# Kernel tuning notes

Measured on AMD Instinct MI355X. Metric: run time of the kernel, lower is better.

## Reference

```python
"""One inference step (DEPTH=2 layers) of a YOCO-style hybrid streaming encoder.

Layer pattern: the first DEPTH//2 layers use a multi-scale causal pooling mixer (PoolFormer style),
the remaining layers use forgetting attention (FoX style) that reads ONE shared K/V / log-forget set
produced from the residual stream after the last pooling layer (including its SwiGLU FFN).
Every sub-layer is pre-RMSNorm + residual; attention uses per-head RMS QK-norm.

Inputs:
  x_prompt   (BATCH, SEQ, D_MODEL)              first SEQ frames of BATCH new streams (positions 0..SEQ-1)
  x_sample   (DEC_BATCH, DEC_SEQ, D_MODEL)      next frames of running streams (positions PAST_LEN..)
  state_pool (N_A_LAYERS, DEC_BATCH, POOL_HIST, D_MODEL)  last 15 normed pooling-input rows per pooling layer
  cache_k    (DEC_BATCH, PAST_LEN, N_HEADS, HEAD_DIM)     shared (QK-normed) keys of cached frames
  cache_v    (DEC_BATCH, PAST_LEN, N_HEADS, HEAD_DIM)     shared values of cached frames
  cache_logf (DEC_BATCH, PAST_LEN, N_HEADS)               per-row, per-head log forget values
  weights (see setup_inputs)

Returns the tuple
  (y_prompt        (BATCH, SEQ, D_MODEL),
   y_sample        (DEC_BATCH, DEC_SEQ, D_MODEL),
   pool_state_p    (N_A_LAYERS, BATCH, POOL_HIST, D_MODEL),
   pool_state_s    (N_A_LAYERS, DEC_BATCH, POOL_HIST, D_MODEL),
   k_prompt        (BATCH, SEQ, N_HEADS, HEAD_DIM),
   v_prompt        (BATCH, SEQ, N_HEADS, HEAD_DIM),
   logf_prompt     (BATCH, SEQ, N_HEADS),
   k_sample        (DEC_BATCH, DEC_SEQ, N_HEADS, HEAD_DIM),
   v_sample        (DEC_BATCH, DEC_SEQ, N_HEADS, HEAD_DIM),
   logf_sample     (DEC_BATCH, DEC_SEQ, N_HEADS))
"""
import jax, jax.numpy as jnp
from jax import lax

D_MODEL = 1024
BATCH = 16
SEQ = 4096
DEPTH = 2
DEC_BATCH = 16
DEC_SEQ = 64
PAST_LEN = 1024

N_A_LAYERS = DEPTH // 2
N_B_LAYERS = DEPTH - N_A_LAYERS
POOL_WINDOWS = (2, 4, 8, 16)
N_POOL_GROUPS = len(POOL_WINDOWS)
POOL_GROUP_WIDTH = D_MODEL // N_POOL_GROUPS
POOL_HIST = max(POOL_WINDOWS) - 1
HEAD_DIM = 64
N_HEADS = D_MODEL // HEAD_DIM
ATTN_WIDTH = N_HEADS * HEAD_DIM
D_FF = -(-8 * D_MODEL // (3 * 256)) * 256
Q_BLOCK = 128
RMS_EPS = 1e-6
NEG_INF = -1e30
FORGET_BIAS_INIT = 2.0


def rms_norm(x, g):
    xf = x.astype(jnp.float32)
    y = xf * lax.rsqrt(jnp.mean(xf * xf, axis=-1, keepdims=True) + RMS_EPS)
    return (y * g.astype(jnp.float32)).astype(x.dtype)


def swiglu_ffn(h, w_gate, w_up, w_down):
    return (jax.nn.silu(h @ w_gate) * (h @ w_up)) @ w_down


def pool_mixer(h, prev, pos0, w_groups, scale):
    '''h: (B,S,D) normed input; prev: (B,POOL_HIST,D) preceding normed rows (zeros if none).
    Group g: trailing mean over POOL_WINDOWS[g] frames (count of available frames) minus the frame,
    then per-group linear map; finally per-channel scale. Returns (out, new_state).'''
    S = h.shape[1]
    ext = jnp.concatenate([prev.astype(h.dtype), h], axis=1)
    cs = jnp.cumsum(ext.astype(jnp.float32), axis=1)
    cs = jnp.pad(cs, ((0, 0), (1, 0), (0, 0)))
    end = cs[:, POOL_HIST + 1:POOL_HIST + 1 + S]
    pos = pos0 + jnp.arange(S, dtype=jnp.int32)
    hf = h.astype(jnp.float32)
    outs = []
    for g, w in enumerate(POOL_WINDOWS):
        sl = slice(g * POOL_GROUP_WIDTH, (g + 1) * POOL_GROUP_WIDTH)
        start = cs[:, POOL_HIST + 1 - w:POOL_HIST + 1 - w + S, sl]
        cnt = jnp.minimum(pos + 1, w).astype(jnp.float32)[None, :, None]
        pooled = (end[..., sl] - start) / cnt - hf[..., sl]
        outs.append(jnp.einsum('bsc,cd->bsd', pooled, w_groups[g].astype(jnp.float32)))
    out = jnp.concatenate(outs, axis=-1) * scale.astype(jnp.float32)
    return out.astype(h.dtype), ext[:, -POOL_HIST:]


def shared_kv(x, g_kv, w_k, w_v, w_f, b_f, g_knorm):
    '''Shared key/value side of every forgetting-attention layer.'''
    B, S, _ = x.shape
    h = rms_norm(x, g_kv)
    k = rms_norm((h @ w_k).reshape(B, S, N_HEADS, HEAD_DIM), g_knorm)
    v = (h @ w_v).reshape(B, S, N_HEADS, HEAD_DIM)
    logf = jax.nn.log_sigmoid((h @ w_f + b_f).astype(jnp.float32))
    return k, v, logf


def fox_attend(q, dq, k, dk, v, q_pos, k_pos):
    '''q (B,Tq,H,Dh), dq (B,Tq,H) cumulative log-forget at queries; k,v (B,Tk,H,Dh), dk (B,Tk,H).
    logit[t,s] = q.k/sqrt(Dh) + (D[t] - D[s]) for s <= t.'''
    s = jnp.einsum('bqhd,bkhd->bhqk', q.astype(jnp.float32), k.astype(jnp.float32)) * (HEAD_DIM ** -0.5)
    s = s + (jnp.transpose(dq, (0, 2, 1))[..., :, None] - jnp.transpose(dk, (0, 2, 1))[..., None, :])
    mask = k_pos[None, :] <= q_pos[:, None]
    p = jax.nn.softmax(jnp.where(mask, s, NEG_INF), axis=-1)
    return jnp.einsum('bhqk,bkhd->bqhd', p, v.astype(jnp.float32))


def fox_prompt(q, k, v, logf):
    '''Full-sequence forgetting attention swept in Q_BLOCK-query blocks.'''
    B, S, H, Dh = q.shape
    d = jnp.cumsum(logf.astype(jnp.float32), axis=1)
    nblk = S // Q_BLOCK
    qb = q.reshape(B, nblk, Q_BLOCK, H, Dh).transpose(1, 0, 2, 3, 4)
    dqb = d.reshape(B, nblk, Q_BLOCK, H).transpose(1, 0, 2, 3)
    starts = jnp.arange(nblk, dtype=jnp.int32) * Q_BLOCK
    k_pos = jnp.arange(S, dtype=jnp.int32)

    def one_block(args):
        qi, dqi, st = args
        return fox_attend(qi, dqi, k, d, v, st + jnp.arange(Q_BLOCK, dtype=jnp.int32), k_pos)

    o = lax.map(one_block, (qb, dqb, starts))
    return o.transpose(1, 0, 2, 3, 4).reshape(B, S, H * Dh)


def fox_sample(q, k_all, v_all, logf_all, past):
    B, T, H, Dh = q.shape
    d = jnp.cumsum(logf_all.astype(jnp.float32), axis=1)
    k_pos = jnp.arange(past + T, dtype=jnp.int32)
    q_pos = past + jnp.arange(T, dtype=jnp.int32)
    o = fox_attend(q, d[:, past:], k_all, d, v_all, q_pos, k_pos)
    return o.reshape(B, T, H * Dh)


def setup_inputs(seed: int = 0) -> dict:
    key = jax.random.key(seed)
    ks = jax.random.split(key, 24)

    def nrm(k, shape, s):
        return jax.random.normal(k, shape, jnp.float32) * s

    return {
        'x_prompt': nrm(ks[0], (BATCH, SEQ, D_MODEL), 1.0),
        'x_sample': nrm(ks[1], (DEC_BATCH, DEC_SEQ, D_MODEL), 1.0),
        'state_pool': nrm(ks[2], (N_A_LAYERS, DEC_BATCH, POOL_HIST, D_MODEL), 1.0),
        'cache_k': nrm(ks[3], (DEC_BATCH, PAST_LEN, N_HEADS, HEAD_DIM), 1.0),
        'cache_v': nrm(ks[4], (DEC_BATCH, PAST_LEN, N_HEADS, HEAD_DIM), 1.0),
        'cache_logf': jax.nn.log_sigmoid(FORGET_BIAS_INIT + nrm(ks[5], (DEC_BATCH, PAST_LEN, N_HEADS), 1.0)),
        'g_mix': 1.0 + nrm(ks[6], (DEPTH, D_MODEL), 0.02),
        'g_ffn': 1.0 + nrm(ks[7], (DEPTH, D_MODEL), 0.02),
        'pool_w': nrm(ks[8], (N_A_LAYERS, N_POOL_GROUPS, POOL_GROUP_WIDTH, POOL_GROUP_WIDTH), POOL_GROUP_WIDTH ** -0.5),
        'pool_scale': 1.0 + nrm(ks[9], (N_A_LAYERS, D_MODEL), 0.02),
        'g_kv': 1.0 + nrm(ks[10], (D_MODEL,), 0.02),
        'w_k': nrm(ks[11], (D_MODEL, ATTN_WIDTH), D_MODEL ** -0.5),
        'w_v': nrm(ks[12], (D_MODEL, ATTN_WIDTH), D_MODEL ** -0.5),
        'w_f': nrm(ks[13], (D_MODEL, N_HEADS), D_MODEL ** -0.5),
        'b_f': FORGET_BIAS_INIT + nrm(ks[14], (N_HEADS,), 0.1),
        'g_knorm': 1.0 + nrm(ks[15], (HEAD_DIM,), 0.02),
        'w_q': nrm(ks[16], (N_B_LAYERS, D_MODEL, ATTN_WIDTH), D_MODEL ** -0.5),
        'g_qnorm': 1.0 + nrm(ks[17], (N_B_LAYERS, HEAD_DIM), 0.02),
        'w_o': nrm(ks[18], (N_B_LAYERS, ATTN_WIDTH, D_MODEL), ATTN_WIDTH ** -0.5),
        'w_gate': nrm(ks[19], (DEPTH, D_MODEL, D_FF), D_MODEL ** -0.5),
        'w_up': nrm(ks[20], (DEPTH, D_MODEL, D_FF), D_MODEL ** -0.5),
        'w_down': nrm(ks[21], (DEPTH, D_FF, D_MODEL), D_FF ** -0.5),
    }


def reference(x_prompt, x_sample, state_pool, cache_k, cache_v, cache_logf,
              g_mix, g_ffn, pool_w, pool_scale,
              g_kv, w_k, w_v, w_f, b_f, g_knorm,
              w_q, g_qnorm, w_o,
              w_gate, w_up, w_down):
    past = cache_k.shape[1]
    B, S, _ = x_prompt.shape
    Bs, Ss, _ = x_sample.shape
    xp, xs = x_prompt, x_sample
    pool_new_p, pool_new_s = [], []
    for l in range(DEPTH):
        if l < N_A_LAYERS:
            hp = rms_norm(xp, g_mix[l])
            hs = rms_norm(xs, g_mix[l])
            yp, stp = pool_mixer(hp, jnp.zeros((B, POOL_HIST, D_MODEL), hp.dtype), 0, pool_w[l], pool_scale[l])
            ys, sts = pool_mixer(hs, state_pool[l], past, pool_w[l], pool_scale[l])
            pool_new_p.append(stp)
            pool_new_s.append(sts)
            xp = xp + yp
            xs = xs + ys
        else:
            j = l - N_A_LAYERS
            if j == 0:
                k_p, v_p, logf_p = shared_kv(xp, g_kv, w_k, w_v, w_f, b_f, g_knorm)
                k_s, v_s, logf_s = shared_kv(xs, g_kv, w_k, w_v, w_f, b_f, g_knorm)
                k_all = jnp.concatenate([cache_k.astype(k_s.dtype), k_s], axis=1)
                v_all = jnp.concatenate([cache_v.astype(v_s.dtype), v_s], axis=1)
                logf_all = jnp.concatenate([cache_logf.astype(jnp.float32), logf_s], axis=1)
            hp = rms_norm(xp, g_mix[l])
            hs = rms_norm(xs, g_mix[l])
            qp = rms_norm((hp @ w_q[j]).reshape(B, S, N_HEADS, HEAD_DIM), g_qnorm[j])
            qs = rms_norm((hs @ w_q[j]).reshape(Bs, Ss, N_HEADS, HEAD_DIM), g_qnorm[j])
            op = fox_prompt(qp, k_p, v_p, logf_p).astype(xp.dtype)
            os_ = fox_sample(qs, k_all, v_all, logf_all, past).astype(xs.dtype)
            xp = xp + op @ w_o[j]
            xs = xs + os_ @ w_o[j]
        xp = xp + swiglu_ffn(rms_norm(xp, g_ffn[l]), w_gate[l], w_up[l], w_down[l])
        xs = xs + swiglu_ffn(rms_norm(xs, g_ffn[l]), w_gate[l], w_up[l], w_down[l])
    pool_state_p = jnp.stack(pool_new_p, axis=0)
    pool_state_s = jnp.stack(pool_new_s, axis=0)
    return (xp, xs, pool_state_p, pool_state_s, k_p, v_p, logf_p, k_s, v_s, logf_s)
```

## Files before the change

kernel.hip:

```cpp
#include <hip/hip_runtime.h>
#include <hip/hip_cooperative_groups.h>
#include <cstdio>
#include <cstdint>
namespace cg = cooperative_groups;
namespace pg8 {
#define PG8_LAS __attribute__((address_space(3)))
typedef unsigned short bf16_t;
typedef short bf16x8 __attribute__((ext_vector_type(8)));
typedef float f32x4 __attribute__((ext_vector_type(4)));
typedef unsigned u32x4 __attribute__((ext_vector_type(4)));
constexpr int BM = 256, BK = 64, HALF = 128, HTB = HALF * BK * 2  , STAGE_BYTES = 8 * HTB, NXCD = 8, WGM = 8;

__host__ __device__ __forceinline__ int lds_byte(int r, int c) { const int st = (r >> 4) * 2 + (c >> 5), rr = r & 15, cc = c & 31, ob = rr * 64 + cc * 2; return st * 1024 + (ob ^ (((ob >> 9) & 1) << 5)); }
__host__ __device__ __forceinline__ void stage_rc(int b, int& R, int& C) { const int st = b / 1024, sb = b % 1024, swz = sb ^ (((sb >> 9) & 1) << 5); R = (st >> 1) * 16 + swz / 64; C = (st & 1) * 32 + (swz % 64) / 2; }
__host__ __device__ __forceinline__ int perm32(int rho) { const int n = rho >> 4, i = rho & 15; return 8 * (i >> 2) + 4 * n + (i & 3); }

struct Unit { int pm, pn; };
struct Gemm { const bf16_t* A; const bf16_t* Bt; int M, N, K; int lda; int acol_pn; };

struct StaticOrder {
    int nM, nN, nwg, G, c;
    __host__ __device__ void init(int M, int N, int G_, int c_) { nM = M / BM; nN = N / BM; nwg = nM * nN; G = G_; c = c_; }
    __host__ __device__ bool next(int i, Unit& u) const {
        const long L = (long)i * G + c; if (L >= nwg) return false;
// ... 337 lines not shown
}

#include <hip/hip_bf16.h>
#include <cmath>
namespace attn_body {
using bf16=__hip_bfloat16;
using bf16x8=__attribute__((ext_vector_type(8)))short;
using s16x4=__attribute__((ext_vector_type(4)))short;
using f32x16=__attribute__((ext_vector_type(16)))float;
using u32x4=__attribute__((ext_vector_type(4)))unsigned;
using f32x4a=__attribute__((ext_vector_type(4)))float;
typedef __attribute__((address_space(3))) const float* lds_cfptr;
typedef __attribute__((address_space(3))) const f32x4a* lds_cf4ptr;
constexpr int BATCH=16,NHEAD=16,SEQ=4096,D=64,DM=NHEAD*D;
constexpr int NW=8,QBLK=32,QB=QBLK*NW,KVBLK=64,NQB=SEQ/QB;
constexpr int ATTN_PITCH=DM, ATTN_UNIT_ROWS=QB;
__device__ __forceinline__ int crow(int r,int hi){return (r&3)+8*(r>>2)+4*hi;}
#define SBAR() __builtin_amdgcn_sched_barrier(0)
__device__ __forceinline__ void cmask(f32x16&p0,f32x16&p1,int jb,int qrel,int hi){
  const float NEG=-INFINITY; int kb=64*jb+4*hi;
  #pragma unroll
  for(int r=0;r<16;++r){int kv=kb+(r&3)+8*(r>>2); if(kv>qrel)p0[r]=NEG; if(kv+32>qrel)p1[r]=NEG;}
}

constexpr int NSLOT=3, SLOTB=8192;
constexpr int LDS_K=0, LDS_V=NSLOT*SLOTB, LDS_WS=2*NSLOT*SLOTB, LDS_OST=LDS_WS+NW*64*4, LDS_BYTES=LDS_OST+NW*4096;
constexpr float C2=0.125f*1.4426950408889634f;
__device__ __forceinline__ void glds16(const void*gsrc,unsigned lds_dst){unsigned keep;
  asm volatile("s_mov_b32 %0, m0\n\ts_mov_b32 m0, %2\n\ts_nop 0\n\tglobal_load_lds_dwordx4 %1, off\n\ts_mov_b32 m0, %0":"=&s"(keep):"v"(gsrc),"s"(lds_dst):"memory");}
__device__ __forceinline__ float max3f(float a,float b,float c){float r;asm("v_max3_f32 %0, %1, %2, %3":"=v"(r):"v"(a),"v"(b),"v"(c));return r;}
__device__ __forceinline__ float max2f(float a,float b){float r;asm("v_max_f32_e32 %0, %1, %2":"=v"(r):"v"(a),"v"(b));return r;}
__device__ __forceinline__ float fadd_s(float a,float b){float r;asm("v_add_f32_e32 %0, %1, %2":"=v"(r):"v"(a),"v"(b));return r;}
__device__ __forceinline__ float fsub_s(float a,float b){float r;asm("v_sub_f32_e32 %0, %1, %2":"=v"(r):"v"(a),"v"(b));return r;}
typedef float f32x2_t __attribute__((ext_vector_type(2))); typedef __bf16 bf16x2_t __attribute__((ext_vector_type(2)));
__device__ __forceinline__ unsigned cvtpk_s(float lo,float hi){f32x2_t v={lo,hi};bf16x2_t b=__builtin_convertvector(v,bf16x2_t);return __builtin_bit_cast(unsigned,b);}
#define WAIT_BAR(N) asm volatile("s_waitcnt vmcnt(" #N ") lgkmcnt(0)\n\ts_barrier":::"memory")

__device__ __forceinline__ void qkt(f32x16&p0,f32x16&p1,const char*Kslot,const bf16x8*qr,int r32,int hi){
  const char*kb=Kslot+hi*1024+r32*16;
  #pragma unroll
  for(int d0=0;d0<4;++d0){
    const bf16x8 b0=*reinterpret_cast<const bf16x8*>(kb+d0*2048);
    const bf16x8 b1=*reinterpret_cast<const bf16x8*>(kb+d0*2048+512);
    {p0=__builtin_amdgcn_mfma_f32_32x32x16_bf16(b0,qr[d0],p0,0,0,0);p1=__builtin_amdgcn_mfma_f32_32x32x16_bf16(b1,qr[d0],p1,0,0,0);}}
}
typedef __attribute__((address_space(3))) const char* lds_cptr;
typedef short v4i16_t __attribute__((ext_vector_type(4)));
__device__ __forceinline__ void kload8(bf16x8*kf,lds_cptr kp){
  kf[0]=*(const __attribute__((address_space(3))) bf16x8*)(kp);      kf[1]=*(const __attribute__((address_space(3))) bf16x8*)(kp+512);
  kf[2]=*(const __attribute__((address_space(3))) bf16x8*)(kp+2048); kf[3]=*(const __attribute__((address_space(3))) bf16x8*)(kp+2560);
  kf[4]=*(const __attribute__((address_space(3))) bf16x8*)(kp+4096); kf[5]=*(const __attribute__((address_space(3))) bf16x8*)(kp+4608);
  kf[6]=*(const __attribute__((address_space(3))) bf16x8*)(kp+6144); kf[7]=*(const __attribute__((address_space(3))) bf16x8*)(kp+6656);
}
__device__ __forceinline__ void kload2(bf16x8*kf,lds_cptr kp,int j){ kf[2*j]=*(const __attribute__((address_space(3))) bf16x8*)(kp+j*2048); kf[2*j+1]=*(const __attribute__((address_space(3))) bf16x8*)(kp+j*2048+512); }
__device__ __forceinline__ s16x4 vtr(lds_cptr p){ return __builtin_bit_cast(s16x4,__builtin_amdgcn_ds_read_tr16_b64_v4i16((__attribute__((address_space(3))) v4i16_t*)p)); }
__device__ __forceinline__ float rowmax(const f32x16&p0,const f32x16&p1){
  float a=max3f(p0[0],p0[1],p1[0]),b=max3f(p0[2],p0[3],p1[1]);a=max3f(a,p1[2],p1[3]);
  #pragma unroll
  for(int r=4;r<16;r+=4){a=max3f(a,p0[r],p0[r+1]);b=max3f(b,p0[r+2],p0[r+3]);a=max3f(a,p1[r],p1[r+1]);b=max3f(b,p1[r+2],p1[r+3]);}
  const float m=max2f(a,b);
  auto rr=__builtin_amdgcn_permlane32_swap(__float_as_uint(m),__float_as_uint(m),false,false);
  return max2f(__uint_as_float(rr[0]),__uint_as_float(rr[1]));
}
__device__ __forceinline__ void pv(f32x16*o,int vb,bf16x8 pa0,bf16x8 pa1,bf16x8 pa2,bf16x8 pa3){
  #pragma unroll
  for(int d0=0;d0<2;++d0){s16x4 lo[4],hi[4];
    #pragma unroll
    for(int ks=0;ks<4;++ks){
      asm volatile("ds_read_b64_tr_b16 %0,%1 offset:%c2":"=&v"(lo[ks]):"v"(vb),"i"(d0*4096+ks*1024):"memory");
      asm volatile("ds_read_b64_tr_b16 %0,%1 offset:%c2":"=&v"(hi[ks]):"v"(vb),"i"(d0*4096+ks*1024+512):"memory");}
    asm volatile("s_waitcnt lgkmcnt(0)":::"memory");SBAR();
    #define PK(k) (bf16x8){lo[k][0],lo[k][1],lo[k][2],lo[k][3],hi[k][0],hi[k][1],hi[k][2],hi[k][3]}
    o[d0]=__builtin_amdgcn_mfma_f32_32x32x16_bf16(pa0,PK(0),o[d0],0,0,0);
    o[d0]=__builtin_amdgcn_mfma_f32_32x32x16_bf16(pa1,PK(1),o[d0],0,0,0);
    o[d0]=__builtin_amdgcn_mfma_f32_32x32x16_bf16(pa2,PK(2),o[d0],0,0,0);
    o[d0]=__builtin_amdgcn_mfma_f32_32x32x16_bf16(pa3,PK(3),o[d0],0,0,0);
    #undef PK
  }
}

#ifndef ATTN_STORE16
#define ATTN_STORE16(p,v) (*(u32x4*)(p)=(v))
#endif
template<int THRL> __device__ __forceinline__ void attn_unit(int b,int h,int qb,const bf16*Q,const bf16*__restrict__ K,const bf16*__restrict__ V,bf16*O,char*shm,lds_cfptr dkl,float lowc,int t0){
  int tid_o=threadIdx.x; asm volatile("":"+v"(tid_o)); const int tid=tid_o,lane=tid&63,r32=lane&31,hi=lane>>5; const int wid=__builtin_amdgcn_readfirstlane(tid>>6);
  const long rowbase=(long)b*SEQ; const int q0=qb*QB;
  const bf16*Qw=Q+(rowbase+q0+wid*QBLK)*DM+h*D;
  const bf16*Kh=K+(rowbase+(long)t0*KVBLK)*DM+h*D,*Vh=V+(rowbase+(long)t0*KVBLK)*DM+h*D;
  const unsigned lds0=(unsigned)(uintptr_t)shm;
  float*wsf=(float*)(shm+LDS_WS)+wid*64;
  const bf16*ksrc=Kh+(long)lane*DM+wid*8;
  const bf16*vsrc=Vh+(long)(16*(wid&3)+(lane>>2))*DM+(wid>>2)*32+(lane&3)*8;
  const unsigned kdst=lds0+LDS_K+wid*1024, vdst=lds0+LDS_V+wid*1024;
  #define DMA_K(t,slot) glds16(ksrc+(long)(t)*KVBLK*DM,(unsigned)__builtin_amdgcn_readfirstlane(kdst+(slot)))
  #define DMA_V(t,slot) glds16(vsrc+(long)(t)*KVBLK*DM,(unsigned)__builtin_amdgcn_readfirstlane(vdst+(slot)))
  const int vb0=(int)(lds0+LDS_V)+((lane>>4)&1)*32+(lane&3)*8+(4*hi+((lane&15)>>2))*64;
  const char*Kbase=shm+LDS_K; bf16x8 kf[8];
  const lds_cptr shm3=(lds_cptr)shm; const lds_cptr kp0=shm3+LDS_K+hi*1024+r32*16; const lds_cptr vp0=shm3+LDS_V+((lane>>4)&1)*32+(lane&3)*8+(4*hi+((lane&15)>>2))*64;
  const int NT=(q0+QB)/KVBLK-t0;
  DMA_K(0,0);DMA_V(0,0);DMA_K(1,SLOTB);
  bf16x8 qr[4];
  #pragma unroll
  for(int d0=0;d0<4;++d0)qr[d0]=*reinterpret_cast<const bf16x8*>(&Qw[(long)r32*DM+d0*16+hi*8]);
  const float dq2=dkl[q0+wid*QBLK+r32]; const lds_cf4ptr dk4=(lds_cf4ptr)dkl+16*t0;
  float mhat=-dq2,l_reg=0.f;f32x16 o[2];o[0]=f32x16{};o[1]=f32x16{};
  #define BINIT(P0,P1,t,NM) do{ const lds_cf4ptr d4_=dk4+16*(t)+hi; _Pragma("unroll") for(int j_=0;j_<4;++j_){ const f32x4a a_=d4_[2*j_], b_=d4_[8+2*j_]; _Pragma("unroll") for(int i_=0;i_<4;++i_){P0[4*j_+i_]=(NM)-a_[i_];P1[4*j_+i_]=(NM)-b_[i_];} } }while(0)
  #define BLOAD(P0,P1,t) do{ const lds_cf4ptr d4_=dk4+16*(t)+hi; _Pragma("unroll") for(int j_=0;j_<4;++j_){ const f32x4a a_=d4_[2*j_], b_=d4_[8+2*j_]; _Pragma("unroll") for(int i_=0;i_<4;++i_){P0[4*j_+i_]=a_[i_];P1[4*j_+i_]=b_[i_];} } }while(0)
  const int qrel=wid*QBLK+r32;
  #define CMASK(P0,P1,t) do{int jb_=(t)-(NT-4); if(jb_>=0)cmask(P0,P1,jb_,qrel,hi);}while(0)
  bool resc=false;
  #define START(P0,P1) do{ const float rm=rowmax(P0,P1); resc=false; \
    { const float dl=rm; mhat=fadd_s(mhat,dl); \
      _Pragma("unroll") for(int r=0;r<16;++r){P0[r]=fsub_s(P0[r],dl);P1[r]=fsub_s(P1[r],dl);} \
      } \
    _Pragma("unroll") for(int r=0;r<16;++r)P0[r]=__builtin_amdgcn_exp2f(P0[r]); }while(0)
  #define RESC() do{ if(resc){ asm volatile("s_waitcnt lgkmcnt(0)":::"memory"); \
      _Pragma("unroll") for(int d_=0;d_<2;++d_) _Pragma("unroll") for(int r=0;r<16;++r)o[d_][r]*=wsf[crow(r,hi)]; } }while(0)
  f32x16 pA0,pA1,pB0,pB1;
  int sl_prev=0,sl_cur=0,sl_next=SLOTB;
  #define ROT() do{sl_prev=sl_cur;sl_cur=sl_next;sl_next=(sl_next==(NSLOT-1)*SLOTB)?0:sl_next+SLOTB;}while(0)
  DMA_K(2,2*SLOTB);
  WAIT_BAR(3);
  BINIT(pA0,pA1,0,dq2);
  qkt(pA0,pA1,Kbase,qr,r32,hi);asm volatile("s_nop 15\n\ts_nop 7":"+v"(pA0),"+v"(pA1));CMASK(pA0,pA1,0);
  START(pA0,pA1);
  { const float nm0_=-mhat; BINIT(pB0,pB1,1,nm0_); }
  _Pragma("unroll") for(int r=0;r<16;++r)pA1[r]=__builtin_amdgcn_exp2f(pA1[r]);
  WAIT_BAR(0);
  DMA_K(3,0);DMA_V(1,SLOTB);
  ROT();
  kload8(kf,kp0+sl_cur);
  WAIT_BAR(2);
  s16x4 vlo[8],vhi[8]; u32x4 pw0,pw1,pw2,pw3;
  #define PKW(P,B) cvtpk_s(P[B],P[B+1])
  #define PAF(k) __builtin_bit_cast(bf16x8,pw##k)
  #define VFR(i) (bf16x8){vlo[i][0],vlo[i][1],vlo[i][2],vlo[i][3],vhi[i][0],vhi[i][1],vhi[i][2],vhi[i][3]}
  #define PIN(x) asm volatile("":"+v"(x))
  #define MX3(a,b,c) __builtin_fmaxf(__builtin_fmaxf((a),(b)),(c))
  #define GAPA(MF,A0,A1,A2,A3,W0,W1,PW) do{ MF; sacc+=A0; sacc+=A1; sacc+=A2; sacc+=A3; PIN(sacc); W0; W1; PIN(PW); SBAR(); }while(0)
  #define EX(v) __builtin_amdgcn_exp2f(v)
  #define GAPB(MF,X,B,G,PI) do{ MF; X[B]=EX(X[B]); X[B+1]=EX(X[B+1]); X[B+2]=EX(X[B+2]); X[B+3]=EX(X[B+3]); PIN(X); if(G){ PI[B]=nmh_-PI[B]; PI[B+1]=nmh_-PI[B+1]; PI[B+2]=nmh_-PI[B+2]; PI[B+3]=nmh_-PI[B+3]; PIN(PI); } SBAR(); }while(0)
  #define VRD(i) do{ vlo[i]=vtr(vp_+(((i)>>2)*4096+((i)&3)*1024)); vhi[i]=vtr(vp_+(((i)>>2)*4096+((i)&3)*1024+512)); }while(0)
  #define KRD(G,j) do{ if(G){ kload2(kf,kp0+sl_next,j); SBAR(); } }while(0)
  #define STEP(C0,C1,P0,P1,t,GK,GV,GL) do{ SBAR(); \
    const lds_cptr vp_=vp0+sl_prev; \
    VRD(0); SBAR(); float sacc=(P0[0]+P0[1]); \
    GAPA(C0=__builtin_amdgcn_mfma_f32_32x32x16_bf16(kf[0],qr[0],C0,0,0,0), P0[2],P0[3],P0[4],P0[5],     pw0[0]=PKW(P0,0), pw0[1]=PKW(P0,2), pw0); \
    VRD(4); SBAR(); GAPA(C1=__builtin_amdgcn_mfma_f32_32x32x16_bf16(kf[1],qr[0],C1,0,0,0), P0[6],P0[7],P0[8],P0[9],     pw0[2]=PKW(P0,4), pw0[3]=PKW(P0,6), pw0); \
    VRD(1); SBAR(); GAPA(C0=__builtin_amdgcn_mfma_f32_32x32x16_bf16(kf[2],qr[1],C0,0,0,0),   P0[10],P0[11],P0[12],P0[13], pw1[0]=PKW(P0,8), pw1[1]=PKW(P0,10), pw1); \
    VRD(5); SBAR(); GAPA(C1=__builtin_amdgcn_mfma_f32_32x32x16_bf16(kf[3],qr[1],C1,0,0,0),   P0[14],P0[15],P1[0],P1[1],   pw1[2]=PKW(P0,12),pw1[3]=PKW(P0,14), pw1); \
    VRD(2); SBAR(); GAPA(C0=__builtin_amdgcn_mfma_f32_32x32x16_bf16(kf[4],qr[2],C0,0,0,0),   P1[2],P1[3],P1[4],P1[5],     pw2[0]=PKW(P1,0), pw2[1]=PKW(P1,2), pw2); \
    VRD(6); SBAR(); GAPA(C1=__builtin_amdgcn_mfma_f32_32x32x16_bf16(kf[5],qr[2],C1,0,0,0),   P1[6],P1[7],P1[8],P1[9],     pw2[2]=PKW(P1,4), pw2[3]=PKW(P1,6), pw2); \
    VRD(3); SBAR(); GAPA(C0=__builtin_amdgcn_mfma_f32_32x32x16_bf16(kf[6],qr[3],C0,0,0,0),   P1[10],P1[11],P1[12],P1[13], pw3[0]=PKW(P1,8), pw3[1]=PKW(P1,10), pw3); \
    VRD(7); SBAR(); GAPA(C1=__builtin_amdgcn_mfma_f32_32x32x16_bf16(kf[7],qr[3],C1,0,0,0),   P1[14],P1[15],0.f,0.f,       pw3[2]=PKW(P1,12),pw3[3]=PKW(P1,14), pw3); \
    l_reg+=sacc; \
    if(GK){DMA_K((t)+3,sl_cur);} if(GV){DMA_V((t)+1,sl_next);} \
    CMASK(C0,C1,t); \
    { float a=MX3(C0[0],C0[1],C1[0]),b=MX3(C0[2],C0[3],C1[1]); a=MX3(a,C1[2],C1[3]); \
      _Pragma("unroll") for(int r=4;r<16;r+=4){a=MX3(a,C0[r],C0[r+1]);b=MX3(b,C0[r+2],C0[r+3]);a=MX3(a,C1[r],C1[r+1]);b=MX3(b,C1[r+2],C1[r+3]);} \
      float rm=__builtin_fmaxf(a,b); { auto rr=__builtin_amdgcn_permlane32_swap(__float_as_uint(rm),__float_as_uint(rm),false,false); rm=__builtin_fmaxf(__uint_as_float(rr[0]),__uint_as_float(rr[1])); } \
      resc=false; \
      if(__builtin_expect(__any(rm>(float)THRL),0)){ const float dl=__builtin_fmaxf(rm,0.f); mhat+=dl; \
        _Pragma("unroll") for(int r=0;r<16;++r){C0[r]-=dl;C1[r]-=dl;} \
        const float f=__builtin_amdgcn_exp2f(-dl); l_reg*=f; if(hi==0)wsf[r32]=f; resc=true; } } \
    const float nmh_=-mhat; if(GL){ BLOAD(P0,P1,(t)+1); } SBAR(); \
    GAPB(o[0]=__builtin_amdgcn_mfma_f32_32x32x16_bf16(PAF(0),VFR(0),o[0],0,0,0), C0,0,GL,P0); \
    GAPB(o[1]=__builtin_amdgcn_mfma_f32_32x32x16_bf16(PAF(0),VFR(4),o[1],0,0,0), C0,4,GL,P0); \
    KRD(GL,0); GAPB(o[0]=__builtin_amdgcn_mfma_f32_32x32x16_bf16(PAF(1),VFR(1),o[0],0,0,0), C0,8,GL,P0); \
    KRD(GL,1); GAPB(o[1]=__builtin_amdgcn_mfma_f32_32x32x16_bf16(PAF(1),VFR(5),o[1],0,0,0), C0,12,GL,P0); \
    KRD(GL,2); GAPB(o[0]=__builtin_amdgcn_mfma_f32_32x32x16_bf16(PAF(2),VFR(2),o[0],0,0,0), C1,0,GL,P1); \
    KRD(GL,3); GAPB(o[1]=__builtin_amdgcn_mfma_f32_32x32x16_bf16(PAF(2),VFR(6),o[1],0,0,0), C1,4,GL,P1); \
    GAPB(o[0]=__builtin_amdgcn_mfma_f32_32x32x16_bf16(PAF(3),VFR(3),o[0],0,0,0), C1,8,GL,P1); \
    GAPB(o[1]=__builtin_amdgcn_mfma_f32_32x32x16_bf16(PAF(3),VFR(7),o[1],0,0,0), C1,12,GL,P1); \
    }while(0)
  int t=1;
  #undef CMASK
  #define CMASK(P0,P1,t) do{}while(0)
  for(;t+5<NT;t+=2){
    STEP(pB0,pB1,pA0,pA1,t,true,true,true);     WAIT_BAR(2); RESC(); ROT();
    STEP(pA0,pA1,pB0,pB1,t+1,true,true,true);   WAIT_BAR(2); RESC(); ROT();
  }
  #undef CMASK
  #define CMASK(P0,P1,t) do{int jb_=(t)-(NT-4); if(jb_>=0)cmask(P0,P1,jb_,qrel,hi);}while(0)
  #define ENDW(tt) do{ if((tt)+3<NT){WAIT_BAR(2);} else if((tt)+2<NT){WAIT_BAR(1);} else {WAIT_BAR(0);} }while(0)
  for(;t+1<NT;t+=2){
    STEP(pB0,pB1,pA0,pA1,t,(t+3<NT),(t+1<NT),(t+1<NT));       ENDW(t);   RESC(); ROT();
    STEP(pA0,pA1,pB0,pB1,t+1,(t+4<NT),(t+2<NT),(t+2<NT));     ENDW(t+1); RESC(); ROT();
  }
  STEP(pB0,pB1,pA0,pA1,NT-1,false,false,false); RESC();
  { float sacc=pB0[0]+pB0[1]; _Pragma("unroll") for(int r=2;r<16;++r)sacc+=pB0[r]; _Pragma("unroll") for(int r=0;r<16;++r)sacc+=pB1[r]; l_reg+=sacc;
    pw0=(u32x4){PKW(pB0,0),PKW(pB0,2),PKW(pB0,4),PKW(pB0,6)};pw1=(u32x4){PKW(pB0,8),PKW(pB0,10),PKW(pB0,12),PKW(pB0,14)};pw2=(u32x4){PKW(pB1,0),PKW(pB1,2),PKW(pB1,4),PKW(pB1,6)};pw3=(u32x4){PKW(pB1,8),PKW(pB1,10),PKW(pB1,12),PKW(pB1,14)};
    SBAR(); pv(o,vb0+sl_cur,PAF(0),PAF(1),PAF(2),PAF(3)); }
  #undef PKW
  #undef PAF
  #undef VFR
  #undef PIN
  #undef MX3
  #undef GAPA
  #undef GAPB
  #undef EX
  #undef VRD
  #undef KRD
  #undef STEP
  #undef ENDW
  {auto rr=__builtin_amdgcn_permlane32_swap(__float_as_uint(l_reg),__float_as_uint(l_reg),false,false);l_reg=__uint_as_float(rr[0])+__uint_as_float(rr[1]);}
  if(hi==0)wsf[32+r32]=l_reg;asm volatile("s_waitcnt lgkmcnt(0)":::"memory");
  float rli[16];
  #pragma unroll
  for(int r=0;r<16;++r)rli[r]=__builtin_amdgcn_rcpf(wsf[32+crow(r,hi)]);
  bf16*Ow=O+(rowbase+q0+wid*QBLK)*DM+h*D;
  { bf16*stg=(bf16*)(shm+LDS_OST)+wid*2048;
    #pragma unroll
    for(int r=0;r<16;++r){const int orow=crow(r,hi);
      #pragma unroll
      for(int d0=0;d0<2;++d0)stg[orow*64+d0*32+r32]=__float2bfloat16(o[d0][r]*rli[r]);}
    asm volatile("s_waitcnt lgkmcnt(0)":::"memory");
    #pragma unroll
    for(int i=0;i<4;++i){const int row=i*8+(lane>>3),ch=lane&7; const u32x4 v=*(const u32x4*)(stg+row*64+ch*8); ATTN_STORE16(Ow+(long)row*DM+ch*8,v);} }
  asm volatile("s_waitcnt lgkmcnt(0)\n\ts_barrier":::"memory");
  #undef BINIT
  #undef BLOAD
  #undef DMA_K
  #undef DMA_V
  #undef CMASK
  #undef START
  #undef RESC
  #undef ROT
}
constexpr int ATTN_LDS_BYTES=LDS_BYTES;
#undef SBAR
#undef WAIT_BAR
}

#define LAS __attribute__((address_space(3)))
typedef unsigned short bf16;
typedef unsigned v4u __attribute__((ext_vector_type(4)));
typedef unsigned v2u __attribute__((ext_vector_type(2)));
typedef float f32x4 __attribute__((ext_vector_type(4)));
typedef float f32x16 __attribute__((ext_vector_type(16)));
typedef short bf16x8 __attribute__((ext_vector_type(8)));

constexpr int MP = 65536, MS = 1024, MT = MP + MS, DMODEL = 1024, FF = 2816, SEQL = 4096, PAST = 1024, SSQ_ = 64, KVS = PAST + SSQ_;
constexpr float LOG2E = 1.4426950408889634f;
constexpr size_t MiB = 1u << 20;
constexpr size_t WS_WPOOL = 0, WS_WGU0 = 1 * MiB, WS_WGU1 = 12 * MiB, WS_WDN0 = 23 * MiB, WS_WDN1 = 29 * MiB, WS_WKVQ = 35 * MiB, WS_WO = 42 * MiB,
                 WS_RSTD = 44 * MiB, WS_SSQ = 45 * MiB, WS_DK2 = 50 * MiB, WS_DKS = 54 * MiB, WS_XB = 64 * MiB, WS_PB = 194 * MiB, WS_R1 = 324 * MiB,
                 WS_KB = WS_R1, WS_VB = WS_R1 + 130 * MiB, WS_QB = WS_R1 + 260 * MiB, WS_GN = 56 * MiB, WS_CTL = 57 * MiB, WS_KVQS = 58 * MiB, WS_END = WS_R1 + 390 * MiB;
constexpr int LDS_BYTES = 147456;
constexpr int DK_OFF = 86016;
static_assert(attn_body::ATTN_LDS_BYTES <= DK_OFF && DK_OFF + 16384 <= LDS_BYTES && pg8::STAGE_BYTES <= LDS_BYTES, "LDS map");

__device__ __forceinline__ float wave_sum(float v) {
#pragma unroll
    for (int o = 1; o < 64; o <<= 1) v += __shfl_xor(v, o);
    return v;
}
__device__ __forceinline__ float wave_max(float v) {
#pragma unroll
    for (int o = 1; o < 64; o <<= 1) v = fmaxf(v, __shfl_xor(v, o));
    return v;
}
__device__ __forceinline__ unsigned pk2(float lo, float hi) { return pg8::cvt_pk_bf16(lo, hi); }
__device__ __forceinline__ float bf2f(unsigned short b) { return __uint_as_float((unsigned)b << 16); }
__device__ __forceinline__ int crow(int r, int hi) { return (r & 3) + 8 * (r >> 2) + 4 * hi; }

struct RmOff { int off; __device__ __forceinline__ int operator()(int n) const { return off + n; } };
struct RmGU  { int up;  __device__ __forceinline__ int operator()(int n) const { return 256 * (n >> 7) + (n & 127) + up * 128; } };
struct RmKVQ { int base; __device__ __forceinline__ int operator()(int n) const { const int l = n & 255; return base + (n & ~255) + 128 * ((l >> 5) & 1) + 32 * (l >> 6) + (l & 31); } };

template <class RowMap> __device__ __forceinline__ void transpose_item(const float* W, int K, int N, bf16* WT, const RowMap rm, const float* kgain, const float* nscale, LAS float* scr, int item, int lane) {
    const int nblk = N / 32, kb = item / nblk, nb = item % nblk, k0 = 64 * kb, n0 = 32 * nb;
    const int n4 = (lane & 7) * 4, kr = lane >> 3;
// ... 313 lines not shown
                const int t0 = tr + 16 * st;
                P1_LOAD(xb_, t0);
                P1_RSTD(true);
#pragma unroll
                for (int r = 0; r < 16; ++r) raw[r] = (raw[r] * rs[r]) * gm;
                P1_STEP(t0, false, PB + (size_t)(row0 + 16 * st) * 1024 + c4, ps_, 4081);
#pragma unroll
                for (int r = 0; r < 16; ++r) prev[r] = raw[r];
            }
        }
        for (int si = bx * 2 + half; si < 64; si += G * 2) {
            const int b = si >> 2, t0 = 16 * (si & 3);
            const float* xb_ = xs + (size_t)b * 64 * 1024 + c4;
            const float* sp_ = a.in[I_SP] + (size_t)b * 15 * 1024 + c4;
            if (t0 > 0) P1_LOAD(xb_, t0 - 16);
            P1_RSTD(t0 > 0);
            if (t0 > 0) {
#pragma unroll
                for (int r = 0; r < 16; ++r) prev[r] = (raw[r] * rs[r]) * gm;
            } else {
                prev[0] = (f32x4){0.f, 0.f, 0.f, 0.f};
#pragma unroll
                for (int r = 1; r < 16; ++r) prev[r] = *(const f32x4*)(sp_ + (size_t)(r - 1) * 1024);
            }
            P1_LOAD(xb_, t0);
            P1_RSTD(true);
#pragma unroll
            for (int r = 0; r < 16; ++r) raw[r] = (raw[r] * rs[r]) * gm;
            P1_STEP(t0, true, PB + (size_t)(MP + 16 * si) * 1024 + c4, out + pg8::O_PSS + (size_t)b * 15 * 1024 + c4, 49);
        }
#undef P1_LOAD
#undef P1_RSTD
#undef P1_STEP
    }
    GSYNC();
    {
        const unsigned* cen = (const unsigned*)(a.ws + WS_CTL); bool okc = (G == 256);
#pragma unroll
        for (int x = 0; x < 8; ++x) okc = okc && (__hip_atomic_load(cen + 64 * x, __ATOMIC_RELAXED, __HIP_MEMORY_SCOPE_AGENT) == 32u);
        if (!okc) vcu = blockIdx.x;
    }

    for (int rep_ = 0; rep_ < NREP(2); ++rep_) { if (rep_) GSYNC(); PHASE_ENTER();
        pg8::Gemm g{PB, WPOOL, MT, 1024, 256, 1024, 256}; pg8::StaticOrder S; S.init(MP, 1024, G, vcu);
        pg8::EpiRes<true, false, false> E{xp, xs, out, XB, SSQ, nullptr};
        pg8::gemm_phase<pg8::EpiRes<true, false, false>, pg8::StaticOrder, PG_ALIGN, true>(lds, g, S, E);
    }
    GSYNC();

    for (int l = 0; l < 2; ++l) {
        if (l == 1) {
            for (int rep_ = 0; rep_ < NREP(5); ++rep_) { if (rep_) GSYNC(); PHASE_ENTER();
                pg8::Gemm g{XB, WKVQ, MT, 3328, 1024, 1024, 0}; pg8::StaticOrder S; S.init(MP, 3328, G, vcu);
                pg8::EpiKVQ E{SSQ, (const float*)(ws + WS_GN), a.in[I_BF], out, KB, (size_t)(130 * MiB / 2)};
                pg8::gemm_phase<pg8::EpiKVQ, pg8::StaticOrder, PG_ALIGN, true>(lds, g, S, E);
            }
            GSYNC();
            for (int rep_ = 0; rep_ < NREP(7); ++rep_) { if (rep_) GSYNC(); PHASE_ENTER();
                const float mq = wave_max(fabsf(a.in[I_GQN][lane])), mk = wave_max(fabsf(a.in[I_GKN][lane]));
                const float lowc = -(0.125f * LOG2E * 64.f) * mq * mk;
                for (int u = bx; u < 256; u += G) {
                    const int b = u >> 4, h = u & 15;
                    {
                        const float* lp = out + pg8::O_LP + ((size_t)b * 4096 + 8 * tid) * 16 + h; float v[8];
#pragma unroll
                        for (int k = 0; k < 8; ++k) v[k] = lp[(size_t)k * 16];
#pragma unroll
                        for (int k = 1; k < 8; ++k) v[k] += v[k - 1];
                        float inc = v[7];
#pragma unroll
                        for (int o = 1; o < 64; o <<= 1) { const float t = __shfl_up(inc, o); if (lane >= o) inc += t; }
                        LAS float* wt = (LAS float*)(lds + DK_OFF + 16384);
                        if (lane == 63) wt[wave] = inc;
                        __syncthreads();
                        float pre = 0.f;
#pragma unroll
                        for (int w = 0; w < 8; ++w) pre += (w < wave) ? wt[w] : 0.f;
                        const float ex = pre + inc - v[7];
                        LAS f32x4* dstl = (LAS f32x4*)(lds + DK_OFF) + 2 * tid;
                        dstl[0] = (f32x4){(v[0] + ex) * LOG2E, (v[1] + ex) * LOG2E, (v[2] + ex) * LOG2E, (v[3] + ex) * LOG2E};
                        dstl[1] = (f32x4){(v[4] + ex) * LOG2E, (v[5] + ex) * LOG2E, (v[6] + ex) * LOG2E, (v[7] + ex) * LOG2E};
                    }
                    __syncthreads();
                    for (int qb = 15; qb >= 0; --qb) {
                        const LAS float* dl = (const LAS float*)(lds + DK_OFF);
                        const float thr = dl[256 * qb] - 2.f * lowc + 45.f;
                        const int jmax = 4 * qb;
                        const bool sk = (lane < jmax) && (dl[64 * lane + 63] > thr);
                        const int t0 = (int)__builtin_popcountll(__ballot(sk)) & ~1;
                        attn_body::attn_unit<8>(b, h, qb, (const attn_body::bf16*)QB, (const attn_body::bf16*)KB, (const attn_body::bf16*)VB, (attn_body::bf16*)OB, (char*)lds_raw,
                                                (const LAS float*)(lds + DK_OFF), lowc, t0);
                    }
                    __syncthreads();
                }
            }
            for (int rep_ = 0; rep_ < NREP(7); ++rep_) { if (rep_) GSYNC(); PHASE_ENTER();
                for (int u = bx; u < 256; u += G) {
                    {
                        const int b = u >> 4, h = u & 15; const float* ls = out + pg8::O_LS + (size_t)b * 64 * 16 + h; const float* cl = a.in[I_CL] + (size_t)b * 1024 * 16 + h; float v[4];
#pragma unroll
                        for (int k = 0; k < 4; ++k) { const int j = 4 * tid + k; v[k] = j < PAST ? cl[(size_t)j * 16] : (j < KVS ? ls[(size_t)(j - PAST) * 16] : 0.f); }
#pragma unroll
                        for (int k = 1; k < 4; ++k) v[k] += v[k - 1];
                        float inc = v[3];
#pragma unroll
                        for (int o = 1; o < 64; o <<= 1) { const float t = __shfl_up(inc, o); if (lane >= o) inc += t; }
                        LAS float* wt = (LAS float*)(lds + DK_OFF + 16384);
                        if (lane == 63) wt[wave] = inc;
                        __syncthreads();
                        float pre = 0.f;
#pragma unroll
                        for (int w = 0; w < 8; ++w) pre += (w < wave) ? wt[w] : 0.f;
                        const float ex = pre + inc - v[3];
                        if (4 * tid < KVS) *(f32x4*)(DKS + (size_t)u * KVS + 4 * tid) = (f32x4){(v[0] + ex) * LOG2E, (v[1] + ex) * LOG2E, (v[2] + ex) * LOG2E, (v[3] + ex) * LOG2E};
                        asm volatile("s_waitcnt vmcnt(0)" ::: "memory"); __syncthreads();
                    }
                    sample_attn(u >> 4, u & 15, a.in[I_CK], a.in[I_CV], (bf16*)(ws + WS_KVQS) - (size_t)MP * 1024, (bf16*)(ws + WS_KVQS + 2 * MiB) - (size_t)MP * 1024, (bf16*)(ws + WS_KVQS + 4 * MiB) - (size_t)MP * 1024, DKS + (size_t)u * KVS, OB, lds, tid, lane, wave);
                }
            }
            GSYNC();
            for (int rep_ = 0; rep_ < NREP(8); ++rep_) { if (rep_) GSYNC(); PHASE_ENTER();
                pg8::Gemm g{OB, WOT, MT, 1024, 1024, 1024, 0}; pg8::StaticOrder S; S.init(MP, 1024, G, vcu);
                pg8::EpiRes<true, true, false> E{out, out + (size_t)MP * 1024, out, XB, SSQ, nullptr};
                pg8::gemm_phase<pg8::EpiRes<true, true, false>, pg8::StaticOrder, PG_ALIGN, true>(lds, g, S, E);
            }
            GSYNC();
        }
#define SROLE_NB(v) ((v) < 16 ? 0 : (v) < 104 ? 2 : (v) < 120 ? 5 : ((v) < 172 && l == 0) ? 9 : 0)
        {
            PHASE_ENTER();
            pg8::Gemm g{XB, (bf16*)(ws + (l ? WS_WGU1 : WS_WGU0)), MT, 5632, 1024, 1024, 0}; pg8::StaticOrder base; base.init(MP, 5632, G, vcu);
            pg8::EpiGU E{SSQ, ACT};
            pg8::RangeOrder S{base, 0, SROLE_NB(vcu), -1, 0};
            pg8::gemm_phase<pg8::EpiGU, pg8::RangeOrder, PG_ALIGN, true>(lds, g, S, E);
        }
        if (vcu < 120 || (vcu < 172 && l == 0)) {
            PHASE_ENTER();
            int role, sidx;
            if (vcu < 16) { role = 1; sidx = vcu; } else if (vcu < 104) { role = 2; sidx = vcu - 16; } else if (vcu < 120) { role = 3; sidx = vcu - 104; } else { role = 4; sidx = vcu - 120; }
            unsigned* cnt = (unsigned*)(ws + WS_CTL + 32768) + l * 256;
            if (role > 1) {
                if (tid == 0) { const unsigned need = role == 3 ? 88u : 16u; unsigned sp = 0;
                    while (__hip_atomic_load(cnt + 64 * (role - 2), __ATOMIC_RELAXED, __HIP_MEMORY_SCOPE_AGENT) < need && ++sp < (1u << 22)) __builtin_amdgcn_s_sleep(2);
                    __builtin_amdgcn_fence(__ATOMIC_ACQUIRE, "agent"); asm volatile("s_waitcnt vmcnt(0)" ::: "memory"); }
                __syncthreads();
            }
            if (role == 1) {
                pg8::OneUnit S1{256 + (sidx >> 2), sidx & 3};
                if (l) { pg8::Gemm g2{OB, WOT, MT, 1024, 1024, 1024, 0}; pg8::EpiRes<true, true, false> E3{xp, xs, out, XB, SSQ, nullptr}; pg8::gemm_phase<pg8::EpiRes<true, true, false>, pg8::OneUnit, PG_ALIGN, true>(lds, g2, S1, E3); }
                else { pg8::Gemm g2{PB, WPOOL, MT, 1024, 256, 1024, 256}; pg8::EpiRes<true, false, false> E2{xp, xs, out, XB, SSQ, nullptr}; pg8::gemm_phase<pg8::EpiRes<true, false, false>, pg8::OneUnit, PG_ALIGN, true>(lds, g2, S1, E2); }
            } else if (role == 2) {
                pg8::Gemm g2{XB, (bf16*)(ws + (l ? WS_WGU1 : WS_WGU0)), MT, 5632, 1024, 1024, 0}; pg8::EpiGU E2{SSQ, ACT};
                pg8::OneUnit S1{256 + sidx / 22, sidx % 22};
                pg8::gemm_phase<pg8::EpiGU, pg8::OneUnit, PG_ALIGN, true>(lds, g2, S1, E2);
            } else if (role == 3) {
                pg8::Gemm g2{ACT, (bf16*)(ws + (l ? WS_WDN1 : WS_WDN0)), MT, 1024, 2816, 2816, 0}; pg8::OneUnit S1{256 + (sidx >> 2), sidx & 3};
                pg8::EpiRes<true, true, true> E2{out, out + (size_t)MP * 1024, out, XB, SSQ, nullptr};
                pg8::gemm_phase<pg8::EpiRes<true, true, true>, pg8::OneUnit, PG_ALIGN, true>(lds, g2, S1, E2);
            } else {
                pg8::Gemm g2{XB, WKVQ, MT, 3328, 1024, 1024, 0}; pg8::OneUnit S1{256 + sidx / 13, sidx % 13};
                pg8::EpiKVQ E2{SSQ, (const float*)(ws + WS_GN), a.in[I_BF], out, (bf16*)(ws + WS_KVQS) - (size_t)MP * 1024, (size_t)(2 * MiB / 2)};
                pg8::gemm_phase<pg8::EpiKVQ, pg8::OneUnit, PG_ALIGN, true>(lds, g2, S1, E2);
            }
            asm volatile("s_waitcnt vmcnt(0)" ::: "memory"); __syncthreads();
            if (tid == 0) { __builtin_amdgcn_fence(__ATOMIC_RELEASE, "agent"); asm volatile("s_waitcnt vmcnt(0)" ::: "memory");
                __hip_atomic_fetch_add(cnt + 64 * (role - 1), 1u, __ATOMIC_RELAXED, __HIP_MEMORY_SCOPE_AGENT); }
        }
        {
            PHASE_ENTER();
            pg8::Gemm g{XB, (bf16*)(ws + (l ? WS_WGU1 : WS_WGU0)), MT, 5632, 1024, 1024, 0}; pg8::StaticOrder base; base.init(MP, 5632, G, vcu);
            pg8::EpiGU E{SSQ, ACT};
            const bool dns = vcu >= 104 && vcu < 120, tk = vcu >= 172 && vcu < 188;
            pg8::RangeOrder S{base, SROLE_NB(vcu), dns ? 21 : 22, tk ? vcu - 172 + 104 : -1, 21};
            pg8::gemm_phase<pg8::EpiGU, pg8::RangeOrder, PG_ALIGN, true>(lds, g, S, E);
        }
// ... 33 lines not shown
```

Before: 3.544 ms.

## Prefetch next query block's K tiles and Q registers during attention tail

Across consecutive causal query blocks of the prompt attention, the next block's skip offset is computed early. Its first three K tiles are issued to LDS via async copies before the final step of the current block, and its Q fragments are loaded into registers. The next attn_unit call then skips those loads and waits on fewer outstanding DMAs. This hides the startup latency of each query block, at the cost of extra registers and tighter coupling of LDS slot usage between iterations.

```diff
diff --git a/kernel.hip b/kernel.hip
--- a/kernel.hip
+++ b/kernel.hip
@@ -443,7 +443,7 @@
 #ifndef ATTN_STORE16
 #define ATTN_STORE16(p,v) (*(u32x4*)(p)=(v))
 #endif
-template<int THRL> __device__ __forceinline__ void attn_unit(int b,int h,int qb,const bf16*Q,const bf16*__restrict__ K,const bf16*__restrict__ V,bf16*O,char*shm,lds_cfptr dkl,float lowc,int t0){
+template<int THRL> __device__ __forceinline__ void attn_unit(int b,int h,int qb,const bf16*Q,const bf16*__restrict__ K,const bf16*__restrict__ V,bf16*O,char*shm,lds_cfptr dkl,float lowc,int t0,int t0n,bool pref,bf16x8(&qr)[4]){
   int tid_o=threadIdx.x; asm volatile("":"+v"(tid_o)); const int tid=tid_o,lane=tid&63,r32=lane&31,hi=lane>>5; const int wid=__builtin_amdgcn_readfirstlane(tid>>6);
   const long rowbase=(long)b*SEQ; const int q0=qb*QB;
   const bf16*Qw=Q+(rowbase+q0+wid*QBLK)*DM+h*D;
@@ -459,10 +459,8 @@
   const char*Kbase=shm+LDS_K; bf16x8 kf[8];
   const lds_cptr shm3=(lds_cptr)shm; const lds_cptr kp0=shm3+LDS_K+hi*1024+r32*16; const lds_cptr vp0=shm3+LDS_V+((lane>>4)&1)*32+(lane&3)*8+(4*hi+((lane&15)>>2))*64;
   const int NT=(q0+QB)/KVBLK-t0;
-  DMA_K(0,0);DMA_V(0,0);DMA_K(1,SLOTB);
-  bf16x8 qr[4];
-  #pragma unroll
-  for(int d0=0;d0<4;++d0)qr[d0]=*reinterpret_cast<const bf16x8*>(&Qw[(long)r32*DM+d0*16+hi*8]);
+  if(!pref){DMA_K(0,0);DMA_V(0,0);DMA_K(1,SLOTB);}else{DMA_V(0,0);}
+  (void)Qw;
   const float dq2=dkl[q0+wid*QBLK+r32]; const lds_cf4ptr dk4=(lds_cf4ptr)dkl+16*t0;
   float mhat=-dq2,l_reg=0.f;f32x16 o[2];o[0]=f32x16{};o[1]=f32x16{};
   #define BINIT(P0,P1,t,NM) do{ const lds_cf4ptr d4_=dk4+16*(t)+hi; _Pragma("unroll") for(int j_=0;j_<4;++j_){ const f32x4a a_=d4_[2*j_], b_=d4_[8+2*j_]; _Pragma("unroll") for(int i_=0;i_<4;++i_){P0[4*j_+i_]=(NM)-a_[i_];P1[4*j_+i_]=(NM)-b_[i_];} } }while(0)
@@ -480,8 +478,7 @@
   f32x16 pA0,pA1,pB0,pB1;
   int sl_prev=0,sl_cur=0,sl_next=SLOTB;
   #define ROT() do{sl_prev=sl_cur;sl_cur=sl_next;sl_next=(sl_next==(NSLOT-1)*SLOTB)?0:sl_next+SLOTB;}while(0)
-  DMA_K(2,2*SLOTB);
-  WAIT_BAR(3);
+  if(!pref){DMA_K(2,2*SLOTB);WAIT_BAR(3);}else{WAIT_BAR(1);}
   BINIT(pA0,pA1,0,dq2);
   qkt(pA0,pA1,Kbase,qr,r32,hi);asm volatile("s_nop 15\n\ts_nop 7":"+v"(pA0),"+v"(pA1));CMASK(pA0,pA1,0);
   START(pA0,pA1);
@@ -548,7 +545,13 @@
     STEP(pB0,pB1,pA0,pA1,t,(t+3<NT),(t+1<NT),(t+1<NT));       ENDW(t);   RESC(); ROT();
     STEP(pA0,pA1,pB0,pB1,t+1,(t+4<NT),(t+2<NT),(t+2<NT));     ENDW(t+1); RESC(); ROT();
   }
+  if(t0n>=0){
+    const bf16*ksn=K+(rowbase+(long)t0n*KVBLK+lane)*DM+h*D+wid*8;
+    glds16(ksn,(unsigned)__builtin_amdgcn_readfirstlane(kdst)); glds16(ksn+(long)KVBLK*DM,(unsigned)__builtin_amdgcn_readfirstlane(kdst+SLOTB)); glds16(ksn+2L*KVBLK*DM,(unsigned)__builtin_amdgcn_readfirstlane(kdst+2*SLOTB));
+  }
   STEP(pB0,pB1,pA0,pA1,NT-1,false,false,false); RESC();
+  if(t0n>=0){ const bf16*Qn=Q+(rowbase+q0-QB+wid*QBLK)*DM+h*D;
+    _Pragma("unroll") for(int d0=0;d0<4;++d0)qr[d0]=*reinterpret_cast<const bf16x8*>(&Qn[(long)r32*DM+d0*16+hi*8]); }
   { float sacc=pB0[0]+pB0[1]; _Pragma("unroll") for(int r=2;r<16;++r)sacc+=pB0[r]; _Pragma("unroll") for(int r=0;r<16;++r)sacc+=pB1[r]; l_reg+=sacc;
     pw0=(u32x4){PKW(pB0,0),PKW(pB0,2),PKW(pB0,4),PKW(pB0,6)};pw1=(u32x4){PKW(pB0,8),PKW(pB0,10),PKW(pB0,12),PKW(pB0,14)};pw2=(u32x4){PKW(pB1,0),PKW(pB1,2),PKW(pB1,4),PKW(pB1,6)};pw3=(u32x4){PKW(pB1,8),PKW(pB1,10),PKW(pB1,12),PKW(pB1,14)};
     SBAR(); pv(o,vb0+sl_cur,PAF(0),PAF(1),PAF(2),PAF(3)); }
@@ -1028,15 +1031,21 @@
                         dstl[1] = (f32x4){(v[4] + ex) * LOG2E, (v[5] + ex) * LOG2E, (v[6] + ex) * LOG2E, (v[7] + ex) * LOG2E};
                     }
                     __syncthreads();
+                    const LAS float* dl = (const LAS float*)(lds + DK_OFF);
+#define ATT_T0(qb_) ((int)__builtin_popcountll(__ballot((lane < 4 * (qb_)) && (dl[64 * lane + 63] > dl[256 * (qb_)] - 2.f * lowc + 45.f))) & ~1)
+                    attn_body::bf16x8 qreg[4]; bool pref = false; int t0c = ATT_T0(15);
+                    {
+                        const attn_body::bf16* Qw = (const attn_body::bf16*)QB + ((size_t)b * 4096 + 15 * 256 + wave * 32 + (lane & 31)) * 1024 + h * 64 + (lane >> 5) * 8;
+#pragma unroll
+                        for (int d0 = 0; d0 < 4; ++d0) qreg[d0] = *reinterpret_cast<const attn_body::bf16x8*>(Qw + d0 * 16);
+                    }
                     for (int qb = 15; qb >= 0; --qb) {
-                        const LAS float* dl = (const LAS float*)(lds + DK_OFF);
-                        const float thr = dl[256 * qb] - 2.f * lowc + 45.f;
-                        const int jmax = 4 * qb;
-                        const bool sk = (lane < jmax) && (dl[64 * lane + 63] > thr);
-                        const int t0 = (int)__builtin_popcountll(__ballot(sk)) & ~1;
+                        const int t0n = qb > 0 ? ATT_T0(qb - 1) : -1;
                         attn_body::attn_unit<8>(b, h, qb, (const attn_body::bf16*)QB, (const attn_body::bf16*)KB, (const attn_body::bf16*)VB, (attn_body::bf16*)OB, (char*)lds_raw,
-                                                (const LAS float*)(lds + DK_OFF), lowc, t0);
+                                                (const LAS float*)(lds + DK_OFF), lowc, t0c, t0n, pref, qreg);
+                        pref = t0n >= 0; t0c = t0n;
                     }
+#undef ATT_T0
                     __syncthreads();
                 }
             }
```

Measured after the change: 3.505 ms. No clear change (-1.1%).
